# Kernel optimization log

Hardware: AMD Instinct MI355X
Metric: run time of the kernel (lower is better)

Reference implementation:

```python
"""Two-layer interleaved bidirectional hybrid encoder trunk applied to two request groups with shared weights.

Layer i uses token mixer (i mod 2): 0 -> differential attention with ALiBi (bidirectional |t-s| penalty),
1 -> grouped FNet Fourier mixing. Each mixer branch is widened Mamba-style: the single combined input
projection also emits a SiLU gate path of the branch width that multiplies the branch output before the
single output projection. Pre-RMSNorm, plain residual adds, one final RMSNorm.

Inputs : x_prompt (BATCH, SEQ, D_MODEL), x_sample (DEC_BATCH, DEC_SEQ, D_MODEL), weights.
Outputs: (y_prompt (BATCH, SEQ, D_MODEL), y_sample (DEC_BATCH, DEC_SEQ, D_MODEL)).
"""
import math
import jax, jax.numpy as jnp
from jax import lax

D_MODEL = 1024
BATCH = 1
SEQ = 16384
DEPTH = 2
DEC_BATCH = 8
DEC_SEQ = 2048

N_MIXERS = 2
N_ATTN_LAYERS = (DEPTH + 1) // 2
N_FNET_LAYERS = DEPTH // 2
DA_HEADS = 8
DA_HEAD_DIM = D_MODEL // DA_HEADS // 2
DA_V_DIM = 2 * DA_HEAD_DIM
FN_GROUPS = 8
FN_GROUP_DIM = D_MODEL // FN_GROUPS
Q_BLOCK = 128
EPS = 1e-6
SUBLN_EPS = 1e-5
LAMBDA_STD = 0.1


def lambda_init_fn(layer_idx):
    return 0.8 - 0.6 * math.exp(-0.3 * layer_idx)


def rmsnorm(x, g, eps=EPS):
    xf = x.astype(jnp.float32)
    xf = xf * lax.rsqrt(jnp.mean(xf * xf, axis=-1, keepdims=True) + eps)
    return (xf * g.astype(jnp.float32)).astype(x.dtype)


def alibi_slopes(n_heads):
    return 2.0 ** (-(8.0 / n_heads) * jnp.arange(1, n_heads + 1, dtype=jnp.float32))


def diff_attn_branch(h, w_in, w_out, lq1, lk1, lq2, lk2, subln_g, lam_init):
    B, S, D = h.shape
    H, d = DA_HEADS, DA_HEAD_DIM
    proj = h @ w_in
    q, k, v, z = jnp.split(proj, 4, axis=-1)
    q = q.reshape(B, S, H, 2, d).transpose(0, 2, 3, 1, 4)
    k = k.reshape(B, S, H, 2, d).transpose(0, 2, 3, 1, 4)
    v = v.reshape(B, S, H, DA_V_DIM).transpose(0, 2, 1, 3)
    f32 = jnp.float32
    lam = (jnp.exp(jnp.sum(lq1.astype(f32) * lk1.astype(f32)))
           - jnp.exp(jnp.sum(lq2.astype(f32) * lk2.astype(f32))) + lam_init)
    slopes = alibi_slopes(H)
    kpos = jnp.arange(S, dtype=f32)
    scale = d ** -0.5

    def block(start):
        qb = lax.dynamic_slice_in_dim(q, start, Q_BLOCK, axis=3)
        s = jnp.einsum('bhmqd,bhmkd->bhmqk', qb, k,
                       preferred_element_type=f32) * scale
        qpos = start.astype(f32) + jnp.arange(Q_BLOCK, dtype=f32)
        dist = jnp.abs(qpos[:, None] - kpos[None, :])
        s = s - (slopes[:, None, None] * dist)[None, :, None]
        p = jax.nn.softmax(s, axis=-1)
        pd = p[:, :, 0] - lam * p[:, :, 1]
        return jnp.einsum('bhqk,bhkv->bhqv', pd.astype(v.dtype), v)

    starts = jnp.arange(S // Q_BLOCK, dtype=jnp.int32) * Q_BLOCK
    o = lax.map(block, starts)
    o = o.transpose(1, 0, 3, 2, 4).reshape(B, S, H, DA_V_DIM)
    o = rmsnorm(o, subln_g, SUBLN_EPS) * (1.0 - lam_init)
    o = o.reshape(B, S, D) * jax.nn.silu(z)
    return o @ w_out


def fourier_branch(h, w_in, w_out):
    B, S, D = h.shape
    u, z = jnp.split(h @ w_in, 2, axis=-1)
    ug = u.astype(jnp.float32).reshape(B, S, FN_GROUPS, FN_GROUP_DIM)
    f = jnp.fft.fft2(ug, axes=(1, 3), norm="ortho").real
    f = f.reshape(B, S, D).astype(h.dtype)
    return (f * jax.nn.silu(z)) @ w_out


def trunk(x, attn_norm, attn_w_in, attn_lambda_q1, attn_lambda_k1, attn_lambda_q2,
          attn_lambda_k2, attn_subln, attn_w_out, fnet_norm, fnet_w_in, fnet_w_out, final_norm):
    for i in range(DEPTH):
        j = i // N_MIXERS
        if i % N_MIXERS == 0:
            h = rmsnorm(x, attn_norm[j])
            x = x + diff_attn_branch(h, attn_w_in[j], attn_w_out[j], attn_lambda_q1[j],
                                     attn_lambda_k1[j], attn_lambda_q2[j], attn_lambda_k2[j],
                                     attn_subln[j], lambda_init_fn(i))
        else:
            h = rmsnorm(x, fnet_norm[j])
            x = x + fourier_branch(h, fnet_w_in[j], fnet_w_out[j])
    return rmsnorm(x, final_norm)


def setup_inputs(seed: int = 0) -> dict:
    key = jax.random.key(seed)
    ks = jax.random.split(key, 16)
    D = D_MODEL
    na, nf = N_ATTN_LAYERS, N_FNET_LAYERS
    nrm = jax.random.normal
    return {
        "x_prompt": nrm(ks[0], (BATCH, SEQ, D), jnp.float32),
        "x_sample": nrm(ks[1], (DEC_BATCH, DEC_SEQ, D), jnp.float32),
        "attn_norm": 1.0 + 0.01 * nrm(ks[2], (na, D), jnp.float32),
        "attn_w_in": nrm(ks[3], (na, D, 4 * D), jnp.float32) * D ** -0.5,
        "attn_lambda_q1": LAMBDA_STD * nrm(ks[4], (na, DA_HEAD_DIM), jnp.float32),
        "attn_lambda_k1": LAMBDA_STD * nrm(ks[5], (na, DA_HEAD_DIM), jnp.float32),
        "attn_lambda_q2": LAMBDA_STD * nrm(ks[6], (na, DA_HEAD_DIM), jnp.float32),
        "attn_lambda_k2": LAMBDA_STD * nrm(ks[7], (na, DA_HEAD_DIM), jnp.float32),
        "attn_subln": 1.0 + 0.01 * nrm(ks[8], (na, DA_V_DIM), jnp.float32),
        "attn_w_out": nrm(ks[9], (na, D, D), jnp.float32) * D ** -0.5,
        "fnet_norm": 1.0 + 0.01 * nrm(ks[10], (nf, D), jnp.float32),
        "fnet_w_in": nrm(ks[11], (nf, D, 2 * D), jnp.float32) * D ** -0.5,
        "fnet_w_out": nrm(ks[12], (nf, D, D), jnp.float32) * D ** -0.5,
        "final_norm": 1.0 + 0.01 * nrm(ks[13], (D,), jnp.float32),
    }


def reference(x_prompt, x_sample, attn_norm, attn_w_in, attn_lambda_q1, attn_lambda_k1,
              attn_lambda_q2, attn_lambda_k2, attn_subln, attn_w_out, fnet_norm, fnet_w_in,
              fnet_w_out, final_norm):
    y_prompt = trunk(x_prompt, attn_norm, attn_w_in, attn_lambda_q1, attn_lambda_k1,
                     attn_lambda_q2, attn_lambda_k2, attn_subln, attn_w_out, fnet_norm,
                     fnet_w_in, fnet_w_out, final_norm)
    y_sample = trunk(x_sample, attn_norm, attn_w_in, attn_lambda_q1, attn_lambda_k1,
                     attn_lambda_q2, attn_lambda_k2, attn_subln, attn_w_out, fnet_norm,
                     fnet_w_in, fnet_w_out, final_norm)
    return (y_prompt, y_sample)
```

## Files before the change

kernel.hip:

```cpp
#include <hip/hip_runtime.h>
#include <hip/hip_cooperative_groups.h>
#include <cstdio>
#include <cstdint>
namespace cg = cooperative_groups;
namespace pg8 {
#define PG8_LAS __attribute__((address_space(3)))
typedef unsigned short bf16_t;
typedef short bf16x8 __attribute__((ext_vector_type(8)));
typedef float f32x4 __attribute__((ext_vector_type(4)));
typedef unsigned u32x4 __attribute__((ext_vector_type(4)));
constexpr int BM = 256, BK = 64, HALF = 128, HTB = HALF * BK * 2  , STAGE_BYTES = 8 * HTB, NXCD = 8, WGM = 8;

__host__ __device__ __forceinline__ int lds_byte(int r, int c) { const int st = (r >> 4) * 2 + (c >> 5), rr = r & 15, cc = c & 31, ob = rr * 64 + cc * 2; return st * 1024 + (ob ^ (((ob >> 9) & 1) << 5)); }
__host__ __device__ __forceinline__ void stage_rc(int b, int& R, int& C) { const int st = b / 1024, sb = b % 1024, swz = sb ^ (((sb >> 9) & 1) << 5); R = (st >> 1) * 16 + swz / 64; C = (st & 1) * 32 + (swz % 64) / 2; }
__host__ __device__ __forceinline__ int perm32(int rho) { const int n = rho >> 4, i = rho & 15; return 8 * (i >> 2) + 4 * n + (i & 3); }

struct Unit { int pm, pn; };
struct Gemm { const bf16_t* A; const bf16_t* Bt; int M, N, K, lda, ldb; };

struct StaticOrder {
    int nM, nN, nwg, G, c;
    __host__ __device__ void init(int M, int N, int G_, int c_) { nM = M / BM; nN = N / BM; nwg = nM * nN; G = G_; c = c_; }
    __host__ __device__ bool next(int i, Unit& u) const {
        const long L = (long)i * G + c; if (L >= nwg) return false;
// ... 196 lines not shown
}


__device__ __attribute__((aligned(256))) unsigned g_bar[XCD_BAR_WORDS];
#ifndef LAS
#define LAS __attribute__((address_space(3)))
#endif
typedef unsigned short bf16_t;
typedef short bf16x8 __attribute__((ext_vector_type(8)));
typedef short s16x4 __attribute__((ext_vector_type(4)));
typedef float f32x4 __attribute__((ext_vector_type(4)));
typedef float f32x16 __attribute__((ext_vector_type(16)));
typedef unsigned u32x4 __attribute__((ext_vector_type(4)));
typedef unsigned u32x2 __attribute__((ext_vector_type(2)));
typedef float f32x2_t __attribute__((ext_vector_type(2)));
typedef __bf16 bf16x2_t __attribute__((ext_vector_type(2)));

constexpr int DM = 1024, MTOT = 32768, SEQP = 16384, SEQS = 2048;
constexpr int NTHR = 512;
constexpr float EPS = 1e-6f, SUBLN_EPS = 1e-5f, LOG2E = 1.4426950408889634f;
constexpr float QSCALE = 0.125f * LOG2E;
constexpr int XB_LDS_OFF = 131072, LDS_TOTAL = 131072 + 256;

__device__ __attribute__((aligned(256))) bf16_t g_w0t[4096 * 1024];
__device__ __attribute__((aligned(256))) bf16_t g_wo0t[1024 * 1024];
__device__ __attribute__((aligned(256))) bf16_t g_ws1[1024 * 1024];
__device__ __attribute__((aligned(256))) bf16_t g_w1t[3072 * 1024];
__device__ __attribute__((aligned(256))) bf16_t g_wo1t[1024 * 1024];
__device__ __attribute__((aligned(256))) bf16_t g_tab128[256 * 128];
__device__ __attribute__((aligned(256))) bf16_t g_tab16[32 * 32];
__device__ __attribute__((aligned(256))) float g_r0[MTOT];
__device__ __attribute__((aligned(256))) float g_ss1[MTOT];
__device__ __attribute__((aligned(256))) float g_ss2[MTOT];
__device__ __attribute__((aligned(256))) unsigned g_nrm[64];
__device__ __attribute__((aligned(256))) unsigned g_ctr[4];

struct Params {
    const float* xp; const float* xs; const float* attn_norm; const float* w_in0; const float* lq1; const float* lk1; const float* lq2; const float* lk2;
    const float* subln; const float* w_out0; const float* fnet_norm; const float* w_in1; const float* w_out1; const float* final_norm;
    float* out; unsigned char* ws; unsigned* bar;
};

__device__ __forceinline__ unsigned pk2(float lo, float hi) { f32x2_t v = {lo, hi}; bf16x2_t b = __builtin_convertvector(v, bf16x2_t); return __builtin_bit_cast(unsigned, b); }
__device__ __forceinline__ float bf_lo(unsigned u) { return __uint_as_float(u << 16); }
__device__ __forceinline__ float bf_hi(unsigned u) { return __uint_as_float(u & 0xffff0000u); }
__device__ __forceinline__ float wave_sum(float v) { v += __shfl_xor(v, 32); v += __shfl_xor(v, 16); v += __shfl_xor(v, 8); v += __shfl_xor(v, 4); v += __shfl_xor(v, 2); v += __shfl_xor(v, 1); return v; }
__device__ __forceinline__ float silu_f(float z) { return z / (1.0f + __expf(-z)); }
__device__ __forceinline__ int crow(int r, int hi) { return (r & 3) + 8 * (r >> 2) + 4 * hi; }
#define BLK_SYNC() __syncthreads()

struct EpiRowBf16 {
    static constexpr bool PERM = true, AFTER_DRAIN = false;
    bf16_t* b0; bf16_t* b1; bf16_t* b2; bf16_t* b3; int ld0, ld1; int split_cols; const float* rstat; int stat_is_sumsq; float scale0; unsigned* nrm;
    __device__ __forceinline__ void operator()(const pg8::f32x4 (&acc)[2][2][4][2], const pg8::Unit& u, int wr, int wc, int fr, int fq) const {
        const int row0 = u.pm * 256 + wr * 64 + fr; int colt = u.pn * 256; const int t = colt / split_cols; colt -= t * split_cols;
        bf16_t* b = (t == 0) ? b0 : (t == 1) ? b1 : (t == 2) ? b2 : b3; const int ld = (t == 0) ? ld0 : ld1; const float sc = (t == 0) ? scale0 : 1.0f;
        const int col0 = colt + wc * 32 + 8 * fq; const bool donrm = (nrm != nullptr) && (t < 2); float mx[2] = {0.f, 0.f};
#pragma unroll
        for (int ai = 0; ai < 2; ++ai)
#pragma unroll
            for (int m = 0; m < 4; ++m) {
                const int row = row0 + ai * 128 + m * 16; float rs = rstat[row];
                if (stat_is_sumsq) rs = rsqrtf(rs * (1.0f / 1024.0f) + EPS);
                rs *= sc; bf16_t* rowp = b + (size_t)row * ld + col0;
#pragma unroll
                for (int bj = 0; bj < 2; ++bj) { const pg8::f32x4 v0 = acc[ai][bj][m][0] * rs, v1 = acc[ai][bj][m][1] * rs;
                    u32x4 w; w.x = pk2(v0[0], v0[1]); w.y = pk2(v0[2], v0[3]); w.z = pk2(v1[0], v1[1]); w.w = pk2(v1[2], v1[3]);
                    *(u32x4*)(rowp + bj * 128) = w;
                    if (donrm) { float ps = (v0[0] * v0[0] + v0[1] * v0[1]) + (v0[2] * v0[2] + v0[3] * v0[3]) + (v1[0] * v1[0] + v1[1] * v1[1]) + (v1[2] * v1[2] + v1[3] * v1[3]);
                        ps += __shfl_xor(ps, 16); ps += __shfl_xor(ps, 32); mx[bj] = fmaxf(mx[bj], ps); } }
            }
        if (donrm) {
#pragma unroll
            for (int bj = 0; bj < 2; ++bj) { float v = mx[bj]; v = fmaxf(v, __shfl_xor(v, 1)); v = fmaxf(v, __shfl_xor(v, 2)); v = fmaxf(v, __shfl_xor(v, 4)); v = fmaxf(v, __shfl_xor(v, 8));
                if ((threadIdx.x & 63) == 0) atomicMax(nrm + t * 32 + ((colt + bj * 128 + wc * 32) >> 6) * 2 + (wc & 1), __float_as_uint(v)); }
        }
    }
};
struct EpiFold {
    static constexpr bool PERM = true, AFTER_DRAIN = false;
    bf16_t* O; int g;
    __device__ __forceinline__ void operator()(const pg8::f32x4 (&acc)[2][2][4][2], const pg8::Unit& u, int wr, int wc, int fr, int fq) const {
        const int col0 = u.pn * 256 + wc * 32 + 8 * fq;
#pragma unroll
        for (int ai = 0; ai < 2; ++ai)
#pragma unroll
            for (int m = 0; m < 4; ++m) {
                const int j = wr * 64 + m * 16 + fr; bf16_t* rowp = O + (size_t)(ai * 1024 + g * 128 + j) * 1024 + col0;
#pragma unroll
                for (int bj = 0; bj < 2; ++bj) { const pg8::f32x4 v0 = acc[ai][bj][m][0], v1 = acc[ai][bj][m][1];
                    u32x4 w; w.x = pk2(v0[0], v0[1]); w.y = pk2(v0[2], v0[3]); w.z = pk2(v1[0], v1[1]); w.w = pk2(v1[2], v1[3]);
                    *(u32x4*)(rowp + bj * 128) = w; }
            }
    }
};
struct EpiResid {
    static constexpr bool PERM = false, AFTER_DRAIN = false;
    const float* resA; const float* resB; float* out; bf16_t* outb; float* ss;
    __device__ __forceinline__ void operator()(const pg8::f32x4 (&acc)[2][2][4][2], const pg8::Unit& u, int wr, int wc, int fr, int fq) const {
        const int row0 = u.pm * 256 + wr * 64 + fr; const int col0 = u.pn * 256 + wc * 32 + 4 * fq;
#pragma unroll
        for (int ai = 0; ai < 2; ++ai)
#pragma unroll
            for (int m = 0; m < 4; ++m) {
                const int row = row0 + ai * 128 + m * 16;
                const float* rp = (row < SEQP) ? (resA + (size_t)row * DM) : (resB + (size_t)(row - SEQP) * DM);
                float s = 0.f;
#pragma unroll
                for (int bj = 0; bj < 2; ++bj)
#pragma unroll
                    for (int n = 0; n < 2; ++n) { const int col = col0 + bj * 128 + n * 16;
                        const pg8::f32x4 r = *(const pg8::f32x4*)(rp + col); const pg8::f32x4 v = r + acc[ai][bj][m][n];
                        *(pg8::f32x4*)(out + (size_t)row * DM + col) = v;
                        if (outb) { u32x2 w; w.x = pk2(v[0], v[1]); w.y = pk2(v[2], v[3]); *(u32x2*)(outb + (size_t)row * DM + col) = w; }
                        s += (v[0] * v[0] + v[1] * v[1]) + (v[2] * v[2] + v[3] * v[3]); }
                s += __shfl_xor(s, 16); s += __shfl_xor(s, 32);
                if (fq == 0) atomicAdd(ss + row, s);
            }
    }
};
struct OneUnit { int pn; __device__ bool next(int i, pg8::Unit& u) const { if (i > 0) return false; u.pm = 0; u.pn = pn; return true; }
    __device__ __forceinline__ void a_ready(const pg8::Unit&) const {} __device__ __forceinline__ void done(const pg8::Unit&) const {} };

__device__ __forceinline__ void transpose_item(const float* W, int ldw, const float* gain, bf16_t* WT, LAS float* scr, int item, int nblk, int lane) {
    const int kb = item / nblk, nb = item % nblk, k0 = 64 * kb, n0 = 32 * nb;
#pragma unroll 8
    for (int i = 0; i < 32; ++i) { const int kk = 2 * i + (lane >> 5); const float gk = gain ? gain[k0 + kk] : 1.0f; scr[kk * 33 + (lane & 31)] = W[(size_t)(k0 + kk) * ldw + n0 + (lane & 31)] * gk; }
    asm volatile("s_waitcnt lgkmcnt(0)" ::: "memory");
    const int c = lane & 7;
#pragma unroll
    for (int j = 0; j < 4; ++j) { const int n = (lane >> 3) + 8 * j; const LAS float* s = scr + (8 * c) * 33 + n;
        u32x4 o; o.x = pk2(s[0 * 33], s[1 * 33]); o.y = pk2(s[2 * 33], s[3 * 33]); o.z = pk2(s[4 * 33], s[5 * 33]); o.w = pk2(s[6 * 33], s[7 * 33]);
        *(u32x4*)(WT + (size_t)(n0 + n) * 1024 + k0 + 8 * c) = o; }
    asm volatile("s_waitcnt lgkmcnt(0)" ::: "memory");
}

__device__ __forceinline__ void phase0(const Params& p, LAS unsigned char* lds, bf16_t* XB) {
    const int tid = threadIdx.x, lane = tid & 63, wave = tid >> 6;
    const int gw = blockIdx.x * 8 + wave, NGW = gridDim.x * 8;
    for (int row = gw; row < MTOT; row += NGW) {
        const float* xr = (row < SEQP) ? (p.xp + (size_t)row * DM) : (p.xs + (size_t)(row - SEQP) * DM);
        f32x4 v[4]; float ss = 0.f;
#pragma unroll
        for (int i = 0; i < 4; ++i) { v[i] = *(const f32x4*)(xr + 4 * (lane + 64 * i)); ss += (v[i][0] * v[i][0] + v[i][1] * v[i][1]) + (v[i][2] * v[i][2] + v[i][3] * v[i][3]); }
        ss = wave_sum(ss);
        if (lane == 0) g_r0[row] = rsqrtf(ss * (1.0f / 1024.0f) + EPS);
#pragma unroll
        for (int i = 0; i < 4; ++i) { u32x2 w; w.x = pk2(v[i][0], v[i][1]); w.y = pk2(v[i][2], v[i][3]); *(u32x2*)(XB + (size_t)row * DM + 4 * (lane + 64 * i)) = w; }
    }
    for (int i = blockIdx.x * NTHR + tid; i < MTOT; i += gridDim.x * NTHR) { g_ss1[i] = 0.f; g_ss2[i] = 0.f; }
    if (blockIdx.x == 0 && tid < 64) { g_nrm[tid] = 0u; if (tid < 4) g_ctr[tid] = 0u; }
    if (blockIdx.x == 0) for (int i = tid; i < XCD_BAR_WORDS; i += NTHR) g_bar[i] = 0u;
    LAS float* scr = (LAS float*)(lds + wave * 8704);
    constexpr int I0 = 16 * 128, I1 = 16 * 32, NIT = I0 + 3 * I1;
    for (int it = gw; it < NIT; it += NGW) {
        int r = it;
        if (r < I0) { transpose_item(p.w_in0, 4096, p.attn_norm, g_w0t, scr, r, 128, lane); continue; } r -= I0;
        if (r < I1) { transpose_item(p.w_out0, 1024, nullptr, g_wo0t, scr, r, 32, lane); continue; } r -= I1;
        if (r < I1) { transpose_item(p.w_in1 + 1024, 2048, p.fnet_norm, g_w1t + (size_t)2048 * 1024, scr, r, 32, lane); continue; } r -= I1;
        transpose_item(p.w_out1, 1024, nullptr, g_wo1t, scr, r, 32, lane);
    }
    for (int i = blockIdx.x * NTHR + tid; i < 1024 * 256; i += gridDim.x * NTHR) {
        const int k = i >> 8, c4 = (i & 255) * 4; const f32x4 w = *(const f32x4*)(p.w_in1 + (size_t)k * 2048 + c4); const float gk = p.fnet_norm[k];
        u32x2 o; o.x = pk2(w[0] * gk, w[1] * gk); o.y = pk2(w[2] * gk, w[3] * gk); *(u32x2*)(g_ws1 + (size_t)k * 1024 + c4) = o;
    }
    for (int i = blockIdx.x * NTHR + tid; i < 256 * 128; i += gridDim.x * NTHR) {
        const int rr = i >> 7, n = i & 127, k = rr & 127, part = rr >> 7; const float th = (float)((k * n) & 127) * (6.283185307179586f / 128.0f);
        const float v = part ? sinf(th) : cosf(th); g_tab128[i] = (bf16_t)(pk2(v, 0.f) & 0xffffu);
    }
    for (int i = blockIdx.x * NTHR + tid; i < 32 * 32; i += gridDim.x * NTHR) {
        const int kk = i >> 5, j = i & 31, k1 = kk & 15, po = kk >> 4, n1 = j & 15, pi = j >> 4; const float th = (float)((k1 * n1) & 15) * (6.283185307179586f / 16.0f);
        float v; if (po == 0) v = pi ? -sinf(th) : cosf(th); else v = pi ? -cosf(th) : -sinf(th);
        g_tab16[i] = (bf16_t)(pk2(v, 0.f) & 0xffffu);
    }
}

constexpr int AT_KP = 144, AT_VP = 320, AT_K2 = 64 * AT_KP, AT_V = 2 * 64 * AT_KP, AT_STAGE = AT_V + 64 * AT_VP, AT_XP = 528;
typedef short v4i16_t __attribute__((ext_vector_type(4)));
__device__ __forceinline__ s16x4 tr_read(LAS const unsigned char* p) { return __builtin_bit_cast(s16x4, __builtin_amdgcn_ds_read_tr16_b64_v4i16((LAS v4i16_t*)p)); }
__device__ __forceinline__ bf16x8 cat8(s16x4 a, s16x4 b) { return (bf16x8){a[0], a[1], a[2], a[3], b[0], b[1], b[2], b[3]}; }
__device__ __forceinline__ bf16x8 neg8(bf16x8 a) { typedef int i32x4 __attribute__((ext_vector_type(4))); i32x4 v = __builtin_bit_cast(i32x4, a); v = v ^ (int)0x80008000; return __builtin_bit_cast(bf16x8, v); }
#define MFMA32(a, b, c) __builtin_amdgcn_mfma_f32_32x32x16_bf16((a), (b), (c), 0, 0, 0)

__device__ __forceinline__ void attn_phase(const Params& p, LAS unsigned char* lds, const bf16_t* Qb, const bf16_t* Kb, const bf16_t* Vb, const bf16_t* Zb, bf16_t* Ob, unsigned* ctr) {
    const int tid = threadIdx.x, lane = tid & 63, wave = __builtin_amdgcn_readfirstlane(tid >> 6), r32 = lane & 31, hi = lane >> 5;
    const int map = wave >> 2, qs = wave & 3;
    float lam;
    { const float a = wave_sum(p.lq1[lane] * p.lk1[lane]), b = wave_sum(p.lq2[lane] * p.lk2[lane]); lam = expf(a) - expf(b) + 0.2f; }
    const int g16 = lane >> 4, i16 = lane & 15, tq = i16 >> 2, tp = i16 & 3;
    LAS unsigned* qword = (LAS unsigned*)(lds + 3 * AT_STAGE);
    for (;;) {
        if (tid == 0) *qword = atomicAdd(ctr, 1u);
        BLK_SYNC();
        const int unit = (int)*qword;
        if (unit >= 2048) break;
        int R0s, S, h, q0;
        if (unit < 1024) { R0s = 0; S = SEQP; h = 7 - (unit >> 7); q0 = (unit & 127) * 128; }
        else { const int v = unit - 1024; h = 7 - (v >> 7); R0s = SEQP + ((v >> 4) & 7) * SEQS; S = SEQS; q0 = (v & 15) * 128; }
        const float slope2 = exp2f(-(float)(h + 1)) * LOG2E;
        const int qrow = R0s + q0 + qs * 32 + r32;
        bf16x8 qf[4];
        { const bf16_t* qp = Qb + (size_t)qrow * DM + h * 128 + map * 64 + hi * 8;
          float qq = 0.f;
#pragma unroll
          for (int st = 0; st < 4; ++st) { qf[st] = *(const bf16x8*)(qp + st * 16);
#pragma unroll
              for (int e = 0; e < 8; ++e) { const float qv = __uint_as_float(((unsigned)(unsigned short)qf[st][e]) << 16); qq = __builtin_fmaf(qv, qv, qq); } }
          qq += __shfl_xor(qq, 32);
#pragma unroll
          for (int sh = 1; sh < 32; sh <<= 1) qq = fmaxf(qq, __shfl_xor(qq, sh));
          LAS float* wst = (LAS float*)(lds + 3 * AT_STAGE + 64);
          if (lane == 0) wst[wave * 2] = qq;
        }
        const int dt0 = q0 >> 6, NTLS = S / 64;
        const float nslope2 = -slope2;
        const float qposf = (float)(q0 + qs * 32 + r32 - 4 * hi);
        float l = 0.f;
        f32x16 o[4];
#pragma unroll
        for (int db = 0; db < 4; ++db)
#pragma unroll
            for (int r = 0; r < 16; ++r) o[db][r] = 0.f;
        const int srow = tid >> 4, sch = tid & 15;
        const bf16_t* gk = Kb + (size_t)(R0s + srow) * DM + h * 128 + sch * 8;
        const ptrdiff_t vk = Vb - Kb;
        const int ldk = (sch >> 3) * AT_K2 + srow * AT_KP + (sch & 7) * 16, ldv = AT_V + srow * AT_VP + sch * 16;
#define AT_GSRC(i) (gk + ((i) >= 2 ? vk : 0) + (size_t)(((i) & 1) * 32) * DM)
#define AT_LDST(i) (((i) >= 2 ? ldv + ((i) & 1) * 32 * AT_VP : ldk + ((i) & 1) * 32 * AT_KP))
        int lbase = dt0, skipat = 0x3fffffff, ntl = 2;
#define TIDX(j) (lbase + (j) + ((lbase + (j) >= skipat) ? 2 : 0))
#pragma unroll 1
        for (int pass = 0; pass < 2; ++pass) {
        if (pass == 1) {
            float lr = l + __shfl_xor(l, 32);
#pragma unroll
            for (int sh = 1; sh < 32; sh <<= 1) lr = fminf(lr, __shfl_xor(lr, sh));
            LAS float* wst = (LAS float*)(lds + 3 * AT_STAGE + 64);
            if (lane == 0) wst[wave * 2 + 1] = lr;
            BLK_SYNC();
            float thr = -1.0e30f;
#pragma unroll
            for (int mm = 0; mm < 2; ++mm) { const int e = (2 * h + mm) * 2;
                const float kn2 = __uint_as_float(g_nrm[32 + e]) + __uint_as_float(g_nrm[32 + e + 1]);
                float qmx = 0.f, lmn = 1.0e30f;
#pragma unroll
                for (int w = 0; w < 4; ++w) { qmx = fmaxf(qmx, wst[(mm * 4 + w) * 2]); lmn = fminf(lmn, wst[(mm * 4 + w) * 2 + 1]); }
                thr = fmaxf(thr, sqrtf(qmx * kn2) * 1.02f - log2f(lmn) + 0.05f); }
            thr += 25.0f - log2f(1.0f - exp2f(-slope2));
            const float dminf = fminf(fmaxf(ceilf(thr / slope2), 1.0f), 1.0e6f); const int dmin = (int)dminf;
            int lo = q0 - dmin + 1; lo = lo < 0 ? 0 : lo; int hiK = q0 + 127 + dmin - 1; hiK = hiK > S - 1 ? S - 1 : hiK;
            int t_lo = lo >> 6, t_hi = hiK >> 6; if (t_hi > NTLS - 1) t_hi = NTLS - 1;
            lbase = t_lo; skipat = dt0; ntl = (t_hi - t_lo + 1) - 2;
        }
        if (ntl > 0) {
        u32x4 stg[4];
#pragma unroll
        for (int i = 0; i < 4; ++i) stg[i] = *(const u32x4*)(AT_GSRC(i) + (size_t)TIDX(0) * 64 * DM);
#pragma unroll
        for (int i = 0; i < 4; ++i) *(LAS u32x4*)(lds + AT_LDST(i)) = stg[i];
        if (ntl > 1) {
#pragma unroll
            for (int i = 0; i < 4; ++i) stg[i] = *(const u32x4*)(AT_GSRC(i) + (size_t)TIDX(1) * 64 * DM);
#pragma unroll
            for (int i = 0; i < 4; ++i) *(LAS u32x4*)(lds + AT_STAGE + AT_LDST(i)) = stg[i];
        }
        if (ntl > 2) {
#pragma unroll
            for (int i = 0; i < 4; ++i) stg[i] = *(const u32x4*)(AT_GSRC(i) + (size_t)TIDX(2) * 64 * DM);
        }
        __builtin_amdgcn_s_waitcnt(0x0F70);
        BLK_SYNC();
        const int koff = map * AT_K2 + r32 * AT_KP + hi * 16, voff = AT_V + (4 * hi + tq) * AT_VP + (16 * (g16 & 1) + 4 * tp) * 2;
        int soff = 0;
        for (int tt = 0; tt < ntl; ++tt) {
            const int s1off = (soff == 2 * AT_STAGE) ? 0 : soff + AT_STAGE, s2off = (s1off == 2 * AT_STAGE) ? 0 : s1off + AT_STAGE;
            f32x16 s0, s1;
#pragma unroll
            for (int r = 0; r < 16; ++r) { s0[r] = 0.f; s1[r] = 0.f; }
            bf16x8 kf0[4], kf1[4];
#pragma unroll
            for (int st = 0; st < 4; ++st) { kf0[st] = *(LAS const bf16x8*)(lds + soff + koff + st * 32); kf1[st] = *(LAS const bf16x8*)(lds + soff + koff + 32 * AT_KP + st * 32); }
#pragma unroll
            for (int st = 0; st < 4; ++st) s0 = MFMA32(kf0[st], qf[st], s0);
#pragma unroll
            for (int st = 0; st < 4; ++st) s1 = MFMA32(kf1[st], qf[st], s1);
            __builtin_amdgcn_sched_barrier(0);
            if (tt + 2 < ntl) {
#pragma unroll
                for (int i = 0; i < 4; ++i) *(LAS u32x4*)(lds + s2off + AT_LDST(i)) = stg[i];
            }
            if (tt + 3 < ntl) {
#pragma unroll
                for (int i = 0; i < 4; ++i) stg[i] = *(const u32x4*)(AT_GSRC(i) + (size_t)TIDX(tt + 3) * 64 * DM);
            }
            LAS const unsigned char* vbase = lds + soff + voff;
            bf16x8 vf[2][4];
#pragma unroll
            for (int ks = 0; ks < 4; ++ks) { LAS const unsigned char* a = vbase + (16 * ks) * AT_VP; vf[0][ks] = cat8(tr_read(a), tr_read(a + 8 * AT_VP)); }
            __builtin_amdgcn_sched_barrier(0);
            const float d0 = qposf - (float)(TIDX(tt) * 64);
            float rs = 0.f;
#pragma unroll
            for (int r = 0; r < 16; ++r) { const float c = (float)((r & 3) + 8 * (r >> 2));
                s0[r] = __builtin_amdgcn_exp2f(__builtin_fmaf(nslope2, fabsf(d0 - c), s0[r]));
                s1[r] = __builtin_amdgcn_exp2f(__builtin_fmaf(nslope2, fabsf(d0 - (32.0f + c)), s1[r]));
                rs += s0[r] + s1[r]; }
            l += rs;
            bf16x8 pf[4];
#pragma unroll
            for (int s = 0; s < 2; ++s) {
                u32x4 w0, w1;
                w0.x = pk2(s0[8 * s + 0], s0[8 * s + 1]); w0.y = pk2(s0[8 * s + 2], s0[8 * s + 3]); w0.z = pk2(s0[8 * s + 4], s0[8 * s + 5]); w0.w = pk2(s0[8 * s + 6], s0[8 * s + 7]);
                w1.x = pk2(s1[8 * s + 0], s1[8 * s + 1]); w1.y = pk2(s1[8 * s + 2], s1[8 * s + 3]); w1.z = pk2(s1[8 * s + 4], s1[8 * s + 5]); w1.w = pk2(s1[8 * s + 6], s1[8 * s + 7]);
                pf[s] = __builtin_bit_cast(bf16x8, w0); pf[2 + s] = __builtin_bit_cast(bf16x8, w1);
            }
            __builtin_amdgcn_sched_barrier(0);
#pragma unroll
            for (int db = 0; db < 4; ++db) {
                if (db < 3) {
#pragma unroll
                    for (int ks = 0; ks < 4; ++ks) { LAS const unsigned char* a = vbase + (16 * ks) * AT_VP + (db + 1) * 64; vf[(db + 1) & 1][ks] = cat8(tr_read(a), tr_read(a + 8 * AT_VP)); }
                }
#pragma unroll
                for (int ks = 0; ks < 4; ++ks) o[db] = MFMA32(vf[db & 1][ks], pf[ks], o[db]);
                __builtin_amdgcn_sched_barrier(0);
            }
            BLK_SYNC();
            soff = s1off;
        }
        }
        }
#undef TIDX
#undef AT_GSRC
#undef AT_LDST
        l += __shfl_xor(l, 32);
        const float inv = 1.0f / l;
#pragma unroll
        for (int db = 0; db < 4; ++db)
#pragma unroll
            for (int r = 0; r < 16; ++r) o[db][r] *= inv;
        LAS unsigned char* xq = lds + (qs * 32 + r32) * AT_XP;
        if (map == 1) {
#pragma unroll
            for (int db = 0; db < 4; ++db)
#pragma unroll
                for (int rg = 0; rg < 4; ++rg) { const int d = 32 * db + 8 * rg + 4 * hi;
                    *(LAS f32x4*)(xq + d * 4) = (f32x4){o[db][4 * rg], o[db][4 * rg + 1], o[db][4 * rg + 2], o[db][4 * rg + 3]}; }
        }
        BLK_SYNC();
        if (map == 0) {
            float ss = 0.f;
#pragma unroll
            for (int db = 0; db < 4; ++db)
#pragma unroll
                for (int rg = 0; rg < 4; ++rg) { const int d = 32 * db + 8 * rg + 4 * hi; const f32x4 o2 = *(LAS const f32x4*)(xq + d * 4);
#pragma unroll
                    for (int e = 0; e < 4; ++e) { const float v = o[db][4 * rg + e] - lam * o2[e]; o[db][4 * rg + e] = v; ss += v * v; } }
            ss += __shfl_xor(ss, 32);
            const float rn = rsqrtf(ss * (1.0f / 128.0f) + SUBLN_EPS) * 0.8f;
            const bf16_t* zp = Zb + (size_t)qrow * DM + h * 128; bf16_t* op = Ob + (size_t)qrow * DM + h * 128;
#pragma unroll
            for (int db = 0; db < 4; ++db)
#pragma unroll
                for (int rg = 0; rg < 4; ++rg) { const int d = 32 * db + 8 * rg + 4 * hi;
                    const f32x4 gg = *(const f32x4*)(p.subln + d); const u32x2 zz = *(const u32x2*)(zp + d);
                    const float v0 = o[db][4 * rg] * rn * gg[0] * silu_f(bf_lo(zz.x)), v1 = o[db][4 * rg + 1] * rn * gg[1] * silu_f(bf_hi(zz.x));
                    const float v2 = o[db][4 * rg + 2] * rn * gg[2] * silu_f(bf_lo(zz.y)), v3 = o[db][4 * rg + 3] * rn * gg[3] * silu_f(bf_hi(zz.y));
                    u32x2 w; w.x = pk2(v0, v1); w.y = pk2(v2, v3); *(u32x2*)(op + d) = w; }
        }
        BLK_SYNC();
    }
}

constexpr int FT_P = 320;
template <int MODE> __device__ __forceinline__ void fft_rows(int unit, int& rbase, int& cc, int& a0, int& a1, int& a2) {
    cc = unit & 7;
    if (MODE == 0) { a0 = unit >> 3; rbase = 0; a1 = 0; a2 = 0; }
    else if (MODE == 1) { a0 = unit >> 7; a1 = (unit >> 3) & 15; rbase = SEQP + a0 * SEQS; a2 = 0; }
    else { if (unit < 1024) { rbase = 0; a0 = unit >> 3; a1 = 128; } else { const int v = unit - 1024; rbase = SEQP + (v >> 7) * SEQS; a0 = (v >> 3) & 15; a1 = 16; } a2 = 0; }
}
template <int MODE> __device__ __forceinline__ const bf16_t* fft_src(const bf16_t* AB, int rbase, int cc, int a0, int a1, int rho, int ch16) {
    int grow, part;
    if (MODE == 0) { part = rho >> 7; grow = (rho & 127) * 128 + a0; }
    else if (MODE == 1) { part = (rho >> 4) & 1; grow = rbase + (rho & 15) * 128 + a1 * 8 + (rho >> 5); }
    else { part = rho >> 7; grow = rbase + a0 * 128 + (rho & 127); }
    return AB + (size_t)grow * 2048 + part * 1024 + cc * 128 + ch16 * 8;
}

template <int MODE> __device__ __forceinline__ void fft_pass(LAS unsigned char* lds, bf16_t* AB, const bf16_t* Z1, bf16_t* FG, int nunits, bf16_t* OUT, const int omask) {
    const int tid = threadIdx.x, lane = tid & 63, wave = __builtin_amdgcn_readfirstlane(tid >> 6), r32 = lane & 31, hi = lane >> 5;
    const int g16 = lane >> 4, i16 = lane & 15, tq = i16 >> 2, tp = i16 & 3;
    const int kb = wave & 3, cbh = wave >> 2;
    bf16x8 Cf[8], Sf[8];
    if (MODE != 1) {
        const int k = 32 * kb + r32;
#pragma unroll
        for (int s = 0; s < 8; ++s) { Cf[s] = *(const bf16x8*)(g_tab128 + k * 128 + 16 * s + 8 * hi); Sf[s] = *(const bf16x8*)(g_tab128 + (128 + k) * 128 + 16 * s + 8 * hi); }
    } else {
#pragma unroll
        for (int s = 0; s < 2; ++s) Cf[s] = *(const bf16x8*)(g_tab16 + r32 * 32 + 16 * s + 8 * hi);
    }
    int unit = blockIdx.x;
    if (unit >= nunits) return;
    int rbase, cc, a0, a1, a2;
    fft_rows<MODE>(unit, rbase, cc, a0, a1, a2);
    u32x4 stg[8];
#pragma unroll
    for (int i = 0; i < 8; ++i) { const int c = tid + 512 * i; stg[i] = *(const u32x4*)fft_src<MODE>(AB, rbase, cc, a0, a1, c >> 4, c & 15); }
    __builtin_amdgcn_s_waitcnt(0x0F70);
    for (;;) {
#pragma unroll
        for (int i = 0; i < 8; ++i) { const int c = tid + 512 * i; *(LAS u32x4*)(lds + (c >> 4) * FT_P + (c & 15) * 16) = stg[i]; }
        BLK_SYNC();
        const int nunit = unit + gridDim.x; const bool has_next = nunit < nunits;
        int nrbase = 0, ncc = 0, na0 = 0, na1 = 0, na2 = 0;
        if (has_next) { fft_rows<MODE>(nunit, nrbase, ncc, na0, na1, na2);
#pragma unroll
            for (int i = 0; i < 8; ++i) { const int c = tid + 512 * i; stg[i] = *(const u32x4*)fft_src<MODE>(AB, nrbase, ncc, na0, na1, c >> 4, c & 15); } }
        if (MODE == 0) {
            const int k1 = 32 * kb + r32, n2 = a0;
            const float ph = (float)((k1 * n2) & 16383) * (1.0f / 16384.0f); const float tc = __builtin_amdgcn_cosf(ph), ts = __builtin_amdgcn_sinf(ph);
#pragma unroll 1
            for (int cbi = 0; cbi < 2; ++cbi) { const int cb = 2 * cbh + cbi;
                LAS const unsigned char* ab = lds + (8 * hi + tq) * FT_P + (32 * cb + 16 * (g16 & 1) + 4 * tp) * 2;
                f32x16 yr, yi;
#pragma unroll
                for (int r = 0; r < 16; ++r) { yr[r] = 0.f; yi[r] = 0.f; }
#pragma unroll
                for (int s = 0; s < 8; ++s) {
                    const bf16x8 af = cat8(tr_read(ab + (16 * s) * FT_P), tr_read(ab + (16 * s + 4) * FT_P));
                    const bf16x8 bf = cat8(tr_read(ab + (128 + 16 * s) * FT_P), tr_read(ab + (128 + 16 * s + 4) * FT_P));
                    const bf16x8 naf = neg8(af), nbf = neg8(bf);
                    yr = MFMA32(af, Cf[s], yr); yr = MFMA32(nbf, Sf[s], yr);
                    yi = MFMA32(naf, Sf[s], yi); yi = MFMA32(nbf, Cf[s], yi);
                }
                bf16_t* orow = OUT + (size_t)((k1 * 128 + n2) & omask) * 2048 + cc * 128 + cb * 32 + 4 * hi;
#pragma unroll
                for (int rg = 0; rg < 4; ++rg) { float a[4], b[4];
#pragma unroll
                    for (int e = 0; e < 4; ++e) { const float vr = yr[4 * rg + e], vi = yi[4 * rg + e]; a[e] = vr * tc + vi * ts; b[e] = vi * tc - vr * ts; }
                    u32x2 w0, w1; w0.x = pk2(a[0], a[1]); w0.y = pk2(a[2], a[3]); w1.x = pk2(b[0], b[1]); w1.y = pk2(b[2], b[3]);
                    *(u32x2*)(orow + 8 * rg) = w0; *(u32x2*)(orow + 1024 + 8 * rg) = w1; }
            }
        } else if (MODE == 1) {
            const int k1 = r32 & 15, po = r32 >> 4, n2 = a1 * 8 + wave;
            const float ph = (float)((k1 * n2) & 2047) * (1.0f / 2048.0f); const float tc = __builtin_amdgcn_cosf(ph); float ts = __builtin_amdgcn_sinf(ph); if (po) ts = -ts;
#pragma unroll 1
            for (int cb = 0; cb < 4; ++cb) {
                LAS const unsigned char* ab = lds + (wave * 32 + 8 * hi + tq) * FT_P + (32 * cb + 16 * (g16 & 1) + 4 * tp) * 2;
                f32x16 y;
#pragma unroll
                for (int r = 0; r < 16; ++r) y[r] = 0.f;
                const bf16x8 f0 = cat8(tr_read(ab), tr_read(ab + 4 * FT_P)), f1 = cat8(tr_read(ab + 16 * FT_P), tr_read(ab + 20 * FT_P));
                y = MFMA32(f0, Cf[0], y); y = MFMA32(f1, Cf[1], y);
                bf16_t* orow = OUT + (size_t)((rbase + k1 * 128 + n2) & omask) * 2048 + po * 1024 + cc * 128 + cb * 32 + 4 * hi;
#pragma unroll
                for (int rg = 0; rg < 4; ++rg) { float a[4];
#pragma unroll
                    for (int e = 0; e < 4; ++e) { const float own = y[4 * rg + e], oth = __shfl_xor(own, 16); a[e] = own * tc + oth * ts; }
                    u32x2 w0; w0.x = pk2(a[0], a[1]); w0.y = pk2(a[2], a[3]); *(u32x2*)(orow + 8 * rg) = w0; }
            }
        } else {
            const int k2 = 32 * kb + r32, k1 = a0, N1 = a1; const float nrm = (N1 == 128) ? 6.905339660024879e-4f : 1.953125e-3f;
            const size_t orow_i = (size_t)(rbase + k1 + N1 * k2);
#pragma unroll 1
            for (int cbi = 0; cbi < 2; ++cbi) { const int cb = 2 * cbh + cbi;
                LAS const unsigned char* ab = lds + (8 * hi + tq) * FT_P + (32 * cb + 16 * (g16 & 1) + 4 * tp) * 2;
                f32x16 y;
#pragma unroll
                for (int r = 0; r < 16; ++r) y[r] = 0.f;
#pragma unroll
                for (int s = 0; s < 8; ++s) {
                    const bf16x8 af = cat8(tr_read(ab + (16 * s) * FT_P), tr_read(ab + (16 * s + 4) * FT_P));
                    const bf16x8 bf = cat8(tr_read(ab + (128 + 16 * s) * FT_P), tr_read(ab + (128 + 16 * s + 4) * FT_P));
                    y = MFMA32(af, Cf[s], y); y = MFMA32(bf, Sf[s], y);
                }
                const bf16_t* zrow = Z1 + orow_i * DM + cc * 128 + cb * 32 + 4 * hi; bf16_t* orow = FG + orow_i * DM + cc * 128 + cb * 32 + 4 * hi;
#pragma unroll
                for (int rg = 0; rg < 4; ++rg) { const u32x2 zz = *(const u32x2*)(zrow + 8 * rg);
                    const float v0 = y[4 * rg] * nrm * silu_f(bf_lo(zz.x)), v1 = y[4 * rg + 1] * nrm * silu_f(bf_hi(zz.x));
                    const float v2 = y[4 * rg + 2] * nrm * silu_f(bf_lo(zz.y)), v3 = y[4 * rg + 3] * nrm * silu_f(bf_hi(zz.y));
                    u32x2 w; w.x = pk2(v0, v1); w.y = pk2(v2, v3); *(u32x2*)(orow + 8 * rg) = w; }
            }
        }
        BLK_SYNC();
        if (!has_next) break;
        unit = nunit; rbase = nrbase; cc = ncc; a0 = na0; a1 = na1; a2 = na2;
    }
}

#ifndef PROBE
#define PROBE 0
#endif
#ifndef PHM
#define PHM 0xffff
#endif
__global__ void __launch_bounds__(NTHR, 2) fwd_kernel(Params p) {
    extern __shared__ __attribute__((aligned(16))) unsigned char lds_raw[];
    LAS unsigned char* lds = (LAS unsigned char*)lds_raw;
    cg::grid_group grid = cg::this_grid();
    if (threadIdx.x < 4) ((LAS unsigned*)(lds + XB_LDS_OFF))[threadIdx.x] = 0u;
    __syncthreads();
    XcdBarrier xbar0; xbar0.bar = p.bar; xbar0.x = 0; xbar0.st = (volatile LAS unsigned*)(lds + XB_LDS_OFF);
    if (p.bar) xbar0 = xcd_barrier_post(p.bar, (volatile LAS unsigned*)(lds + XB_LDS_OFF));
    const size_t REG = (size_t)MTOT * DM;
    bf16_t* R0 = (bf16_t*)p.ws; bf16_t* R1 = R0 + REG; bf16_t* R2 = R1 + REG; bf16_t* R3 = R2 + REG;
    bf16_t* XB = (bf16_t*)p.out;

    if (PHM & 1) phase0(p, lds, XB);
#if PROBE & 4
    phase0(p, lds, XB);
#endif

    XcdBarrier xbar;
    if (p.bar) { xbar = xbar0; xcd_barrier(xbar); }
    else { grid.sync(); xbar = xcd_barrier_post(g_bar, (volatile LAS unsigned*)(lds + XB_LDS_OFF)); }
#if PROBE & 16
    xcd_barrier(xbar); xcd_barrier(xbar); xcd_barrier(xbar); xcd_barrier(xbar); xcd_barrier(xbar); xcd_barrier(xbar); xcd_barrier(xbar); xcd_barrier(xbar);
#endif
    if (PHM & 2) {
        pg8::Gemm gm{XB, g_w0t, MTOT, 4096, 1024, 1024, 1024}; pg8::StaticOrder S; S.init(MTOT, 4096, gridDim.x, blockIdx.x);
        EpiRowBf16 E{R0, R1, R2, R3, DM, DM, 1024, g_r0, 0, QSCALE, g_nrm};
        pg8::gemm_phase<EpiRowBf16, pg8::StaticOrder, true, true>(lds, gm, S, E);
#if PROBE & 1
        pg8::gemm_phase<EpiRowBf16, pg8::StaticOrder, true, true>(lds, gm, S, E);
#endif
    }
    xcd_barrier(xbar);
    if ((PHM & 512) && blockIdx.x < 32) {
        const int fu = blockIdx.x, g = fu >> 2; pg8::Gemm gm{g_tab128, g_ws1 + g * 128, 256, 1024, 128, 128, 1024}; OneUnit S{fu & 3}; EpiFold E{g_w1t, g};
        pg8::gemm_phase<EpiFold, OneUnit, false, true>(lds, gm, S, E);
    }
#if PROBE & 2
    attn_phase(p, lds, R0, R1, R2, R3, (bf16_t*)p.out + REG, &g_ctr[1]);
#endif
    if (PHM & 4) attn_phase(p, lds, R0, R1, R2, R3, R0, &g_ctr[0]);
    xcd_barrier(xbar);
    if (PHM & 8) {
        pg8::Gemm gm{R0, g_wo0t, MTOT, 1024, 1024, 1024, 1024}; pg8::StaticOrder S; S.init(MTOT, 1024, gridDim.x, blockIdx.x);
        EpiResid E{p.xp, p.xs, p.out, R3, g_ss1};
        pg8::gemm_phase<EpiResid, pg8::StaticOrder, true, true>(lds, gm, S, E);
#if PROBE & 1
        { EpiResid E2{p.xp, p.xs, p.out, R3, g_r0}; pg8::gemm_phase<EpiResid, pg8::StaticOrder, true, true>(lds, gm, S, E2); }
#endif
    }
    xcd_barrier(xbar);
    if (PHM & 16) {
        pg8::Gemm gm{R3, g_w1t, MTOT, 3072, 1024, 1024, 1024}; pg8::StaticOrder S; S.init(MTOT, 3072, gridDim.x, blockIdx.x);
        EpiRowBf16 E{R1, R0, R0, R0, 2048, DM, 2048, g_ss1, 1, 1.0f, nullptr};
        pg8::gemm_phase<EpiRowBf16, pg8::StaticOrder, true, true>(lds, gm, S, E);
#if PROBE & 1
        pg8::gemm_phase<EpiRowBf16, pg8::StaticOrder, true, true>(lds, gm, S, E);
#endif
    }
    xcd_barrier(xbar);
#if PROBE & 64
    fft_pass<0>(lds, R1, nullptr, nullptr, 1024, R3, 16383);
    fft_pass<1>(lds, R1, nullptr, nullptr, 1024, R3, 16383);
#endif
    if (PHM & 32) fft_pass<0>(lds, R1, nullptr, nullptr, 1024, R1, 0x7fffffff);
    if (PHM & 64) fft_pass<1>(lds, R1, nullptr, nullptr, 1024, R1, 0x7fffffff);
    xcd_barrier(xbar);
    if (PHM & 128) fft_pass<2>(lds, R1, R0, R3, 2048, nullptr, 0);
#if PROBE & 8
    fft_pass<2>(lds, R1, R0, R3, 2048, nullptr, 0);
#endif
    xcd_barrier(xbar);
    if (PHM & 256) {
        pg8::Gemm gm{R3, g_wo1t, MTOT, 1024, 1024, 1024, 1024}; pg8::StaticOrder S; S.init(MTOT, 1024, gridDim.x, blockIdx.x);
        EpiResid E{p.out, p.out + (size_t)SEQP * DM, p.out, nullptr, g_ss2};
        pg8::gemm_phase<EpiResid, pg8::StaticOrder, true, true>(lds, gm, S, E);
    }
    xcd_barrier(xbar);
    const int lane = threadIdx.x & 63, wave = threadIdx.x >> 6;
    for (int row = blockIdx.x * 8 + wave; row < MTOT; row += gridDim.x * 8) {
        const float rs = rsqrtf(g_ss2[row] * (1.0f / 1024.0f) + EPS); float* orow = p.out + (size_t)row * DM;
#pragma unroll
        for (int i = 0; i < 4; ++i) { const int c = 4 * (lane + 64 * i); f32x4 v = *(const f32x4*)(orow + c); const f32x4 gg = *(const f32x4*)(p.final_norm + c);
            v[0] *= rs * gg[0]; v[1] *= rs * gg[1]; v[2] *= rs * gg[2]; v[3] *= rs * gg[3]; *(f32x4*)(orow + c) = v; }
    }
}

extern "C" void kernel_launch(void* const* d_in, const int* in_sizes, int n_in, void* d_out, int out_size, void* d_ws, size_t ws_size, hipStream_t stream) {
    static int grid = 0;
    if (grid == 0) {
        int dev = 0, cus = 0, per_cu = 0;
        if (n_in != 14 || ws_size < (size_t)4 * MTOT * DM * 2) { fprintf(stderr, "kernel_launch: unexpected problem shape (n_in %d, ws %zu)\n", n_in, ws_size); grid = -1; return; }
        hipGetDevice(&dev); hipDeviceGetAttribute(&cus, hipDeviceAttributeMultiprocessorCount, dev);
        if (hipFuncSetAttribute((const void*)fwd_kernel, hipFuncAttributeMaxDynamicSharedMemorySize, LDS_TOTAL) != hipSuccess) { fprintf(stderr, "kernel_launch: hipFuncSetAttribute failed\n"); grid = -1; return; }
        if (hipOccupancyMaxActiveBlocksPerMultiprocessor(&per_cu, (const void*)fwd_kernel, NTHR, LDS_TOTAL) != hipSuccess || per_cu < 1) { fprintf(stderr, "kernel_launch: occupancy query says %d blocks per CU\n", per_cu); per_cu = 1; }
        (void)hipGetLastError();
        grid = cus * 1;
    }
    if (grid < 0) return;
    Params p{};
    const size_t WS_MAP = (size_t)4 * MTOT * DM * 2;
    if (ws_size >= WS_MAP + sizeof(unsigned) * XCD_BAR_WORDS) {
        p.bar = (unsigned*)((unsigned char*)d_ws + WS_MAP);
        if (hipMemsetAsync(p.bar, 0, sizeof(unsigned) * XCD_BAR_WORDS, stream) != hipSuccess) { fprintf(stderr, "kernel_launch: barrier memset failed\n"); return; }
    }
    p.xp = (const float*)d_in[0]; p.xs = (const float*)d_in[1]; p.attn_norm = (const float*)d_in[2]; p.w_in0 = (const float*)d_in[3];
    p.lq1 = (const float*)d_in[4]; p.lk1 = (const float*)d_in[5]; p.lq2 = (const float*)d_in[6]; p.lk2 = (const float*)d_in[7];
    p.subln = (const float*)d_in[8]; p.w_out0 = (const float*)d_in[9]; p.fnet_norm = (const float*)d_in[10]; p.w_in1 = (const float*)d_in[11];
    p.w_out1 = (const float*)d_in[12]; p.final_norm = (const float*)d_in[13];
    p.out = (float*)d_out; p.ws = (unsigned char*)d_ws;
    void* args[] = {&p};
    const hipError_t e = hipLaunchCooperativeKernel((const void*)fwd_kernel, dim3(grid), dim3(NTHR), args, LDS_TOTAL, stream);
    if (e != hipSuccess) fprintf(stderr, "kernel_launch: cooperative launch failed: %s (grid %d)\n", hipGetErrorString(e), grid);
}
```

Baseline: 1.634 ms.

## Move per-group DFT from folded weights into the FFT passes

Previously the first FNet DFT stage was folded into the input projection weights, which made that GEMM produce N=3072 outputs, required an extra fold GEMM, and needed a separate scaled-weight copy. Now the input GEMM emits only the 2048 raw columns, and the FFT passes 0 and 1 apply the 128-point group DFT themselves on the fly with MFMA on a staged LDS tile before the existing twiddle steps. This cuts GEMM FLOPs and the Fourier-expanded intermediate traffic (half the loads in passes 0/1). In exchange the FFT passes do extra MFMA work and one more block sync, and the buffers are reassigned.

```diff
diff --git a/kernel.hip b/kernel.hip
--- a/kernel.hip
+++ b/kernel.hip
@@ -372,17 +372,13 @@
     if (blockIdx.x == 0 && tid < 64) { g_nrm[tid] = 0u; if (tid < 4) g_ctr[tid] = 0u; }
     if (blockIdx.x == 0) for (int i = tid; i < XCD_BAR_WORDS; i += NTHR) g_bar[i] = 0u;
     LAS float* scr = (LAS float*)(lds + wave * 8704);
-    constexpr int I0 = 16 * 128, I1 = 16 * 32, NIT = I0 + 3 * I1;
+    constexpr int I0 = 16 * 128, I1 = 16 * 32, I2 = 16 * 64, NIT = I0 + 2 * I1 + I2;
     for (int it = gw; it < NIT; it += NGW) {
         int r = it;
         if (r < I0) { transpose_item(p.w_in0, 4096, p.attn_norm, g_w0t, scr, r, 128, lane); continue; } r -= I0;
         if (r < I1) { transpose_item(p.w_out0, 1024, nullptr, g_wo0t, scr, r, 32, lane); continue; } r -= I1;
-        if (r < I1) { transpose_item(p.w_in1 + 1024, 2048, p.fnet_norm, g_w1t + (size_t)2048 * 1024, scr, r, 32, lane); continue; } r -= I1;
+        if (r < I2) { transpose_item(p.w_in1, 2048, p.fnet_norm, g_w1t, scr, r, 64, lane); continue; } r -= I2;
         transpose_item(p.w_out1, 1024, nullptr, g_wo1t, scr, r, 32, lane);
-    }
-    for (int i = blockIdx.x * NTHR + tid; i < 1024 * 256; i += gridDim.x * NTHR) {
-        const int k = i >> 8, c4 = (i & 255) * 4; const f32x4 w = *(const f32x4*)(p.w_in1 + (size_t)k * 2048 + c4); const float gk = p.fnet_norm[k];
-        u32x2 o; o.x = pk2(w[0] * gk, w[1] * gk); o.y = pk2(w[2] * gk, w[3] * gk); *(u32x2*)(g_ws1 + (size_t)k * 1024 + c4) = o;
     }
     for (int i = blockIdx.x * NTHR + tid; i < 256 * 128; i += gridDim.x * NTHR) {
         const int rr = i >> 7, n = i & 127, k = rr & 127, part = rr >> 7; const float th = (float)((k * n) & 127) * (6.283185307179586f / 128.0f);
@@ -592,7 +588,7 @@
     }
 }
 
-constexpr int FT_P = 320;
+constexpr int FT_P = 320, FT_U = 256 * FT_P, FT_UP = 272;
 template <int MODE> __device__ __forceinline__ void fft_rows(int unit, int& rbase, int& cc, int& a0, int& a1, int& a2) {
     cc = unit & 7;
     if (MODE == 0) { a0 = unit >> 3; rbase = 0; a1 = 0; a2 = 0; }
@@ -600,43 +596,63 @@
     else { if (unit < 1024) { rbase = 0; a0 = unit >> 3; a1 = 128; } else { const int v = unit - 1024; rbase = SEQP + (v >> 7) * SEQS; a0 = (v >> 3) & 15; a1 = 16; } a2 = 0; }
 }
 template <int MODE> __device__ __forceinline__ const bf16_t* fft_src(const bf16_t* AB, int rbase, int cc, int a0, int a1, int rho, int ch16) {
-    int grow, part;
-    if (MODE == 0) { part = rho >> 7; grow = (rho & 127) * 128 + a0; }
-    else if (MODE == 1) { part = (rho >> 4) & 1; grow = rbase + (rho & 15) * 128 + a1 * 8 + (rho >> 5); }
-    else { part = rho >> 7; grow = rbase + a0 * 128 + (rho & 127); }
-    return AB + (size_t)grow * 2048 + part * 1024 + cc * 128 + ch16 * 8;
+    if (MODE == 0) return AB + (size_t)(rho * 128 + a0) * 1024 + cc * 128 + ch16 * 8;
+    if (MODE == 1) return AB + (size_t)(rbase + (rho & 15) * 128 + a1 * 8 + (rho >> 4)) * 1024 + cc * 128 + ch16 * 8;
+    return AB + (size_t)(rbase + a0 * 128 + (rho & 127)) * 2048 + (rho >> 7) * 1024 + cc * 128 + ch16 * 8;
 }
 
 template <int MODE> __device__ __forceinline__ void fft_pass(LAS unsigned char* lds, bf16_t* AB, const bf16_t* Z1, bf16_t* FG, int nunits, bf16_t* OUT, const int omask) {
     const int tid = threadIdx.x, lane = tid & 63, wave = __builtin_amdgcn_readfirstlane(tid >> 6), r32 = lane & 31, hi = lane >> 5;
     const int g16 = lane >> 4, i16 = lane & 15, tq = i16 >> 2, tp = i16 & 3;
     const int kb = wave & 3, cbh = wave >> 2;
-    bf16x8 Cf[8], Sf[8];
-    if (MODE != 1) {
-        const int k = 32 * kb + r32;
-#pragma unroll
-        for (int s = 0; s < 8; ++s) { Cf[s] = *(const bf16x8*)(g_tab128 + k * 128 + 16 * s + 8 * hi); Sf[s] = *(const bf16x8*)(g_tab128 + (128 + k) * 128 + 16 * s + 8 * hi); }
-    } else {
-#pragma unroll
-        for (int s = 0; s < 2; ++s) Cf[s] = *(const bf16x8*)(g_tab16 + r32 * 32 + 16 * s + 8 * hi);
+    bf16x8 Cf[8], Sf[8], Df[2];
+    { const int k = 32 * kb + r32;
+#pragma unroll
+      for (int s = 0; s < 8; ++s) { Cf[s] = *(const bf16x8*)(g_tab128 + k * 128 + 16 * s + 8 * hi); Sf[s] = *(const bf16x8*)(g_tab128 + (128 + k) * 128 + 16 * s + 8 * hi); } }
+    if (MODE == 1) {
+#pragma unroll
+        for (int s = 0; s < 2; ++s) Df[s] = *(const bf16x8*)(g_tab16 + r32 * 32 + 16 * s + 8 * hi);
     }
     int unit = blockIdx.x;
     if (unit >= nunits) return;
     int rbase, cc, a0, a1, a2;
     fft_rows<MODE>(unit, rbase, cc, a0, a1, a2);
-    u32x4 stg[8];
-#pragma unroll
-    for (int i = 0; i < 8; ++i) { const int c = tid + 512 * i; stg[i] = *(const u32x4*)fft_src<MODE>(AB, rbase, cc, a0, a1, c >> 4, c & 15); }
+    constexpr int NCH = (MODE == 2) ? 8 : 4;
+    u32x4 stg[NCH];
+#pragma unroll
+    for (int i = 0; i < NCH; ++i) { const int c = tid + 512 * i; stg[i] = *(const u32x4*)fft_src<MODE>(AB, rbase, cc, a0, a1, c >> 4, c & 15); }
     __builtin_amdgcn_s_waitcnt(0x0F70);
     for (;;) {
-#pragma unroll
-        for (int i = 0; i < 8; ++i) { const int c = tid + 512 * i; *(LAS u32x4*)(lds + (c >> 4) * FT_P + (c & 15) * 16) = stg[i]; }
+        if (MODE == 2) {
+#pragma unroll
+            for (int i = 0; i < NCH; ++i) { const int c = tid + 512 * i; *(LAS u32x4*)(lds + (c >> 4) * FT_P + (c & 15) * 16) = stg[i]; }
+        } else {
+#pragma unroll
+            for (int i = 0; i < NCH; ++i) { const int c = tid + 512 * i; *(LAS u32x4*)(lds + FT_U + (c >> 4) * FT_UP + (c & 15) * 16) = stg[i]; }
+        }
         BLK_SYNC();
         const int nunit = unit + gridDim.x; const bool has_next = nunit < nunits;
         int nrbase = 0, ncc = 0, na0 = 0, na1 = 0, na2 = 0;
         if (has_next) { fft_rows<MODE>(nunit, nrbase, ncc, na0, na1, na2);
 #pragma unroll
-            for (int i = 0; i < 8; ++i) { const int c = tid + 512 * i; stg[i] = *(const u32x4*)fft_src<MODE>(AB, nrbase, ncc, na0, na1, c >> 4, c & 15); } }
+            for (int i = 0; i < NCH; ++i) { const int c = tid + 512 * i; stg[i] = *(const u32x4*)fft_src<MODE>(AB, nrbase, ncc, na0, na1, c >> 4, c & 15); } }
+        if (MODE != 2) {
+#pragma unroll 1
+            for (int rbi = 0; rbi < 2; ++rbi) { const int rho = 32 * (2 * cbh + rbi) + r32;
+                LAS const unsigned char* up = lds + FT_U + rho * FT_UP + hi * 16;
+                f32x16 ya, yb;
+#pragma unroll
+                for (int r = 0; r < 16; ++r) { ya[r] = 0.f; yb[r] = 0.f; }
+#pragma unroll
+                for (int s = 0; s < 8; ++s) { const bf16x8 uf = *(LAS const bf16x8*)(up + s * 32); ya = MFMA32(Cf[s], uf, ya); yb = MFMA32(Sf[s], uf, yb); }
+                const int rowa = (MODE == 0) ? rho : ((rho >> 4) * 32 + (rho & 15)), rowb = rowa + ((MODE == 0) ? 128 : 16);
+                LAS unsigned char* pa = lds + rowa * FT_P + (32 * kb + 4 * hi) * 2; LAS unsigned char* pb = lds + rowb * FT_P + (32 * kb + 4 * hi) * 2;
+#pragma unroll
+                for (int rg = 0; rg < 4; ++rg) { u32x2 wa, wb; wa.x = pk2(ya[4 * rg], ya[4 * rg + 1]); wa.y = pk2(ya[4 * rg + 2], ya[4 * rg + 3]); wb.x = pk2(yb[4 * rg], yb[4 * rg + 1]); wb.y = pk2(yb[4 * rg + 2], yb[4 * rg + 3]);
+                    *(LAS u32x2*)(pa + 16 * rg) = wa; *(LAS u32x2*)(pb + 16 * rg) = wb; }
+            }
+            BLK_SYNC();
+        }
         if (MODE == 0) {
             const int k1 = 32 * kb + r32, n2 = a0;
             const float ph = (float)((k1 * n2) & 16383) * (1.0f / 16384.0f); const float tc = __builtin_amdgcn_cosf(ph), ts = __builtin_amdgcn_sinf(ph);
@@ -672,7 +688,7 @@
 #pragma unroll
                 for (int r = 0; r < 16; ++r) y[r] = 0.f;
                 const bf16x8 f0 = cat8(tr_read(ab), tr_read(ab + 4 * FT_P)), f1 = cat8(tr_read(ab + 16 * FT_P), tr_read(ab + 20 * FT_P));
-                y = MFMA32(f0, Cf[0], y); y = MFMA32(f1, Cf[1], y);
+                y = MFMA32(f0, Df[0], y); y = MFMA32(f1, Df[1], y);
                 bf16_t* orow = OUT + (size_t)((rbase + k1 * 128 + n2) & omask) * 2048 + po * 1024 + cc * 128 + cb * 32 + 4 * hi;
 #pragma unroll
                 for (int rg = 0; rg < 4; ++rg) { float a[4];
@@ -747,10 +763,6 @@
 #endif
     }
     xcd_barrier(xbar);
-    if ((PHM & 512) && blockIdx.x < 32) {
-        const int fu = blockIdx.x, g = fu >> 2; pg8::Gemm gm{g_tab128, g_ws1 + g * 128, 256, 1024, 128, 128, 1024}; OneUnit S{fu & 3}; EpiFold E{g_w1t, g};
-        pg8::gemm_phase<EpiFold, OneUnit, false, true>(lds, gm, S, E);
-    }
 #if PROBE & 2
     attn_phase(p, lds, R0, R1, R2, R3, (bf16_t*)p.out + REG, &g_ctr[1]);
 #endif
@@ -766,28 +778,21 @@
     }
     xcd_barrier(xbar);
     if (PHM & 16) {
-        pg8::Gemm gm{R3, g_w1t, MTOT, 3072, 1024, 1024, 1024}; pg8::StaticOrder S; S.init(MTOT, 3072, gridDim.x, blockIdx.x);
-        EpiRowBf16 E{R1, R0, R0, R0, 2048, DM, 2048, g_ss1, 1, 1.0f, nullptr};
+        pg8::Gemm gm{R3, g_w1t, MTOT, 2048, 1024, 1024, 1024}; pg8::StaticOrder S; S.init(MTOT, 2048, gridDim.x, blockIdx.x);
+        EpiRowBf16 E{R0, R1, R1, R1, DM, DM, 1024, g_ss1, 1, 1.0f, nullptr};
         pg8::gemm_phase<EpiRowBf16, pg8::StaticOrder, true, true>(lds, gm, S, E);
 #if PROBE & 1
         pg8::gemm_phase<EpiRowBf16, pg8::StaticOrder, true, true>(lds, gm, S, E);
 #endif
     }
     xcd_barrier(xbar);
-#if PROBE & 64
-    fft_pass<0>(lds, R1, nullptr, nullptr, 1024, R3, 16383);
-    fft_pass<1>(lds, R1, nullptr, nullptr, 1024, R3, 16383);
-#endif
-    if (PHM & 32) fft_pass<0>(lds, R1, nullptr, nullptr, 1024, R1, 0x7fffffff);
-    if (PHM & 64) fft_pass<1>(lds, R1, nullptr, nullptr, 1024, R1, 0x7fffffff);
+    if (PHM & 32) fft_pass<0>(lds, R0, nullptr, nullptr, 1024, R2, 0x7fffffff);
+    if (PHM & 64) fft_pass<1>(lds, R0, nullptr, nullptr, 1024, R2, 0x7fffffff);
     xcd_barrier(xbar);
-    if (PHM & 128) fft_pass<2>(lds, R1, R0, R3, 2048, nullptr, 0);
-#if PROBE & 8
-    fft_pass<2>(lds, R1, R0, R3, 2048, nullptr, 0);
-#endif
+    if (PHM & 128) fft_pass<2>(lds, R2, R1, R0, 2048, nullptr, 0);
     xcd_barrier(xbar);
     if (PHM & 256) {
-        pg8::Gemm gm{R3, g_wo1t, MTOT, 1024, 1024, 1024, 1024}; pg8::StaticOrder S; S.init(MTOT, 1024, gridDim.x, blockIdx.x);
+        pg8::Gemm gm{R0, g_wo1t, MTOT, 1024, 1024, 1024, 1024}; pg8::StaticOrder S; S.init(MTOT, 1024, gridDim.x, blockIdx.x);
         EpiResid E{p.out, p.out + (size_t)SEQP * DM, p.out, nullptr, g_ss2};
         pg8::gemm_phase<EpiResid, pg8::StaticOrder, true, true>(lds, gm, S, E);
     }
```

After: 1.589 ms. -2.7%, faster.
